# Kernel tuning notes

Hardware: AMD Instinct MI355X
Metric: run time of the kernel (lower is better)

Reference implementation:

```python
"""Hybrid bidirectional encoder trunk: DEPTH layers of a single gated parallel-branch mixer sub-layer.

Each layer: h_n = RMSNorm(h); one combined input projection of h_n whose columns are split into
  * branch A (windowed GQA, 8 q heads / 2 kv heads, head_dim 64, |i-j| <= 128 band, per-head sink logit,
    partial rotary on first 16 dims of each head, theta 500000) plus its SiLU gate path (512),
  * branch B (FNet-style Fourier mixing on 4 channel groups of 128: Re(FFT2 over (positions, group channels)),
    orthonormal scaling, then a per-group linear map) plus its SiLU gate path (512),
  * two per-channel sigmoid merge gates of width D_MODEL (one per branch).
Each branch output (times SiLU gate) is projected to D_MODEL, the projections are merged by the sigmoid gates,
then one output projection and a residual add. Then a Gemma-3n style per-layer input embedding is added:
  h += (p[i] @ W_pe) * sigmoid(RMSNorm(h) @ W_pg).
A final RMSNorm is applied. The same weights are used for two request groups.

Inputs:  x_prompt (BATCH, SEQ, D_MODEL), x_sample (DEC_BATCH, DEC_SEQ, D_MODEL),
         p_prompt (DEPTH, BATCH, SEQ, PLE_DIM), p_sample (DEPTH, DEC_BATCH, DEC_SEQ, PLE_DIM), weights.
Outputs: (y_prompt (BATCH, SEQ, D_MODEL), y_sample (DEC_BATCH, DEC_SEQ, D_MODEL)).
"""
import math
import jax, jax.numpy as jnp
from jax import lax
import numpy as np

D_MODEL = 1024
BATCH = 16
SEQ = 4096
DEPTH = 4
DEC_BATCH = 4
DEC_SEQ = 8192

N_HEADS = 8
N_KV_HEADS = 2
HEAD_DIM = 64
ATT_WIDTH = N_HEADS * HEAD_DIM
KV_WIDTH = N_KV_HEADS * HEAD_DIM
WINDOW = 128
BLOCK = 128
ROPE_DIM = HEAD_DIM // 4
ROPE_THETA = 500000.0
F_GROUPS = 4
F_GROUP_DIM = 128
F_WIDTH = F_GROUPS * F_GROUP_DIM
PLE_DIM = 256
EPS = 1e-6

SPLITS = [ATT_WIDTH, KV_WIDTH, KV_WIDTH, ATT_WIDTH, F_WIDTH, F_WIDTH, D_MODEL, D_MODEL]
IN_WIDTH = sum(SPLITS)
SPLIT_IDX = list(np.cumsum(SPLITS)[:-1])


def rmsnorm(x, g):
    xf = x.astype(jnp.float32)
    y = xf * lax.rsqrt(jnp.mean(xf * xf, axis=-1, keepdims=True) + EPS)
    return (y * g.astype(jnp.float32)).astype(x.dtype)


def partial_rope(x, pos):
    half = ROPE_DIM // 2
    inv_freq = ROPE_THETA ** (-jnp.arange(0, ROPE_DIM, 2, dtype=jnp.float32) / ROPE_DIM)
    ang = pos.astype(jnp.float32)[:, None] * inv_freq[None, :]
    cos = jnp.cos(ang)[None, :, None, :].astype(x.dtype)
    sin = jnp.sin(ang)[None, :, None, :].astype(x.dtype)
    x1 = x[..., :half]
    x2 = x[..., half:ROPE_DIM]
    return jnp.concatenate([x1 * cos - x2 * sin, x2 * cos + x1 * sin, x[..., ROPE_DIM:]], axis=-1)


def band_attention(q, k, v, sink):
    B, S = q.shape[0], q.shape[1]
    nb = S // BLOCK
    R = N_HEADS // N_KV_HEADS
    qb = q.reshape(B, nb, BLOCK, N_KV_HEADS, R, HEAD_DIM)
    pad = ((0, 0), (BLOCK, BLOCK), (0, 0), (0, 0))
    kp = jnp.pad(k, pad).reshape(B, nb + 2, BLOCK, N_KV_HEADS, HEAD_DIM)
    vp = jnp.pad(v, pad).reshape(B, nb + 2, BLOCK, N_KV_HEADS, HEAD_DIM)
    kw = jnp.concatenate([kp[:, :-2], kp[:, 1:-1], kp[:, 2:]], axis=2)
    vw = jnp.concatenate([vp[:, :-2], vp[:, 1:-1], vp[:, 2:]], axis=2)
    s = jnp.einsum('bnqgrd,bnkgd->bngrqk', qb, kw).astype(jnp.float32) * (1.0 / math.sqrt(HEAD_DIM))
    qi = jnp.arange(BLOCK)[:, None]
    ki = jnp.arange(3 * BLOCK)[None, :]
    rel = ki - BLOCK - qi
    jpos = jnp.arange(nb)[:, None, None] * BLOCK + (ki - BLOCK)[None]
    valid = (jnp.abs(rel)[None] <= WINDOW) & (jpos >= 0) & (jpos < S)
    s = jnp.where(valid[None, :, None, None], s, -1e30)
    sk = sink.astype(jnp.float32).reshape(N_KV_HEADS, R)[None, None, :, :, None, None]
    m = jnp.maximum(jnp.max(s, axis=-1, keepdims=True), sk)
    e = jnp.exp(s - m)
    pr = (e / (jnp.sum(e, axis=-1, keepdims=True) + jnp.exp(sk - m))).astype(v.dtype)
    o = jnp.einsum('bngrqk,bnkgd->bnqgrd', pr, vw)
    return o.reshape(B, S, ATT_WIDTH)


def fourier_mix(u, w_fmix):
    B, S = u.shape[0], u.shape[1]
    ug = u.reshape(B, S, F_GROUPS, F_GROUP_DIM).astype(jnp.float32)
    f = jnp.real(jnp.fft.fft2(ug, axes=(1, 3), norm='ortho')).astype(u.dtype)
    y = jnp.einsum('bsgc,gcd->bsgd', f, w_fmix)
    return y.reshape(B, S, F_WIDTH)


def trunk(x, p, ln1, w_in, sink, w_fmix, w_ao, w_fo, w_out, w_pe, ln_pg, w_pg, ln_f):
    B, S, _ = x.shape
    pos = jnp.arange(S)
    h = x
    for i in range(DEPTH):
        hn = rmsnorm(h, ln1[i])
        z = hn @ w_in[i]
        q, k, v, ga, uf, gf, mga, mgf = jnp.split(z, SPLIT_IDX, axis=-1)
        q = partial_rope(q.reshape(B, S, N_HEADS, HEAD_DIM), pos)
        k = partial_rope(k.reshape(B, S, N_KV_HEADS, HEAD_DIM), pos)
        v = v.reshape(B, S, N_KV_HEADS, HEAD_DIM)
        a = band_attention(q, k, v, sink[i]) * jax.nn.silu(ga)
        f = fourier_mix(uf, w_fmix[i]) * jax.nn.silu(gf)
        merged = jax.nn.sigmoid(mga) * (a @ w_ao[i]) + jax.nn.sigmoid(mgf) * (f @ w_fo[i])
        h = h + merged @ w_out[i]
        gate = jax.nn.sigmoid(rmsnorm(h, ln_pg[i]) @ w_pg[i])
        h = h + (p[i].astype(h.dtype) @ w_pe[i]) * gate
    return rmsnorm(h, ln_f)


def setup_inputs(seed: int = 0) -> dict:
    key = jax.random.key(seed)
    ks = jax.random.split(key, 16)
    f32 = jnp.float32
    nrm = lambda k, shape, scale: jax.random.normal(k, shape, f32) * scale
    return {
        "x_prompt": nrm(ks[0], (BATCH, SEQ, D_MODEL), 1.0),
        "x_sample": nrm(ks[1], (DEC_BATCH, DEC_SEQ, D_MODEL), 1.0),
        "p_prompt": nrm(ks[2], (DEPTH, BATCH, SEQ, PLE_DIM), 1.0),
        "p_sample": nrm(ks[3], (DEPTH, DEC_BATCH, DEC_SEQ, PLE_DIM), 1.0),
        "ln1": 1.0 + nrm(ks[4], (DEPTH, D_MODEL), 0.01),
        "w_in": nrm(ks[5], (DEPTH, D_MODEL, IN_WIDTH), D_MODEL ** -0.5),
        "sink": nrm(ks[6], (DEPTH, N_HEADS), 0.5),
        "w_fmix": nrm(ks[7], (DEPTH, F_GROUPS, F_GROUP_DIM, F_GROUP_DIM), F_GROUP_DIM ** -0.5),
        "w_ao": nrm(ks[8], (DEPTH, ATT_WIDTH, D_MODEL), ATT_WIDTH ** -0.5),
        "w_fo": nrm(ks[9], (DEPTH, F_WIDTH, D_MODEL), F_WIDTH ** -0.5),
        "w_out": nrm(ks[10], (DEPTH, D_MODEL, D_MODEL), 0.5 * D_MODEL ** -0.5),
        "w_pe": nrm(ks[11], (DEPTH, PLE_DIM, D_MODEL), 0.5 * PLE_DIM ** -0.5),
        "ln_pg": 1.0 + nrm(ks[12], (DEPTH, D_MODEL), 0.01),
        "w_pg": nrm(ks[13], (DEPTH, D_MODEL, D_MODEL), D_MODEL ** -0.5),
        "ln_f": 1.0 + nrm(ks[14], (D_MODEL,), 0.01),
    }


def reference(x_prompt, x_sample, p_prompt, p_sample, ln1, w_in, sink, w_fmix, w_ao, w_fo,
              w_out, w_pe, ln_pg, w_pg, ln_f):
    y_prompt = trunk(x_prompt, p_prompt, ln1, w_in, sink, w_fmix, w_ao, w_fo, w_out, w_pe, ln_pg, w_pg, ln_f)
    y_sample = trunk(x_sample, p_sample, ln1, w_in, sink, w_fmix, w_ao, w_fo, w_out, w_pe, ln_pg, w_pg, ln_f)
    return (y_prompt, y_sample)
```

## Files before the change

kernel.hip:

```cpp
#include <hip/hip_runtime.h>
#include <hip/hip_cooperative_groups.h>
#include <cstdio>
#include <cstdint>
namespace cg = cooperative_groups;

#define LAS __attribute__((address_space(3)))
typedef _Float16 h16;
typedef _Float16 h16x8 __attribute__((ext_vector_type(8)));
typedef _Float16 h16x4 __attribute__((ext_vector_type(4)));
typedef _Float16 h16x2 __attribute__((ext_vector_type(2)));
typedef float f32x4 __attribute__((ext_vector_type(4)));
typedef float f32x2 __attribute__((ext_vector_type(2)));
typedef float f32x16 __attribute__((ext_vector_type(16)));
typedef short v4i16_t __attribute__((ext_vector_type(4)));

constexpr int DM = 1024, DEPTH = 4, ZW = 4352, PLE = 256;
constexpr int C_Q = 0, C_K = 512, C_V = 640, C_GA = 768, C_UF = 1280, C_GF = 1792, C_MGA = 2304, C_MGF = 3328;
constexpr int MG_MAX = 65536;
constexpr float EPS = 1e-6f;
constexpr size_t LW_IN = 0, LW_AO = LW_IN + (size_t)ZW * DM, LW_FO = LW_AO + (size_t)DM * 512, LW_OUT = LW_FO + (size_t)DM * 512,
                 LW_PG = LW_OUT + (size_t)DM * DM, LW_PE = LW_PG + (size_t)DM * DM, LW_FM = LW_PE + (size_t)DM * PLE, LW_SZ = LW_FM + 4 * 128 * 128;
constexpr size_t WS_Z = 0;
constexpr size_t WS_G = WS_Z + (size_t)MG_MAX * ZW * 2;
constexpr size_t WS_HA = WS_G + (size_t)MG_MAX * 2048;
// ... 136 lines not shown
__device__ __forceinline__ h16x8 pack8(f32x4 a, f32x4 b) { h16x8 o; o[0] = (h16)a[0]; o[1] = (h16)a[1]; o[2] = (h16)a[2]; o[3] = (h16)a[3]; o[4] = (h16)b[0]; o[5] = (h16)b[1]; o[6] = (h16)b[2]; o[7] = (h16)b[3]; return o; }
struct EpiZ { h16* z; const float* part; bool dry;
    __device__ __forceinline__ void operator()(const Acc& acc, const Unit& u, int wr, int wc, int fr, int fq) const {
        EPI_ROWS( const float rs = rstd_from(part, r); EPI_COLS( if (!dry) *(h16x8*)(z + (size_t)r * ZW + c) = pack8(v0 * rs, v1 * rs); ) )
    } };
struct EpiD1 { h16* z; bool dry;
    __device__ __forceinline__ void operator()(const Acc& acc, const Unit& u, int wr, int wc, int fr, int fq) const {
        EPI_ROWS( EPI_COLS( h16x8* p = (h16x8*)(z + (size_t)r * ZW + C_MGA + c); const h16x8 gte = *p; h16x8 o;
            _Pragma("unroll") for (int i = 0; i < 4; ++i) { o[i] = (h16)(v0[i] * sigm((float)gte[i])); o[4 + i] = (h16)(v1[i] * sigm((float)gte[4 + i])); } if (!dry) *p = o; ) )
    } };
struct EpiD2 { h16* z; bool dry;
    __device__ __forceinline__ void operator()(const Acc& acc, const Unit& u, int wr, int wc, int fr, int fq) const {
        EPI_ROWS( EPI_COLS( h16x8* p = (h16x8*)(z + (size_t)r * ZW + C_MGA + c); const h16x8 t1 = *p; const h16x8 gte = *(const h16x8*)(z + (size_t)r * ZW + C_MGF + c); h16x8 o;
            _Pragma("unroll") for (int i = 0; i < 4; ++i) { o[i] = (h16)((float)t1[i] + v0[i] * sigm((float)gte[i])); o[4 + i] = (h16)((float)t1[4 + i] + v1[i] * sigm((float)gte[4 + i])); } if (!dry) *p = o; ) )
    } };
struct EpiE { const float* hsrc; float* out; h16* z; float* part; bool dry;
    __device__ __forceinline__ void operator()(const Acc& acc, const Unit& u, int wr, int wc, int fr, int fq) const {
        EPI_ROWS( float ss = 0.f;
            EPI_COLS( const f32x4* hp = (const f32x4*)(hsrc + (size_t)r * DM + c); const f32x4 a = hp[0] + v0, b = hp[1] + v1; f32x4* op = (f32x4*)(out + (size_t)r * DM + c); if (!dry) { op[0] = a; op[1] = b;
                *(h16x8*)(z + (size_t)r * ZW + C_MGF + c) = pack8(a, b); } ss += (a[0] * a[0] + a[1] * a[1]) + (a[2] * a[2] + a[3] * a[3]) + (b[0] * b[0] + b[1] * b[1]) + (b[2] * b[2] + b[3] * b[3]); )
            ss += __shfl_xor(ss, 16); ss += __shfl_xor(ss, 32); if (fq == 0 && !dry) part[(size_t)r * 16 + u.pn * 4 + wc] = ss; )
    } };
struct EpiF1 { h16* z; const float* part; bool dry;
    __device__ __forceinline__ void operator()(const Acc& acc, const Unit& u, int wr, int wc, int fr, int fq) const {
        EPI_ROWS( const float rs = rstd_from(part, r); EPI_COLS( h16x8 o;
            _Pragma("unroll") for (int i = 0; i < 4; ++i) { o[i] = (h16)sigm(v0[i] * rs); o[4 + i] = (h16)sigm(v1[i] * rs); } if (!dry) *(h16x8*)(z + (size_t)r * ZW + C_MGA + c) = o; ) )
    } };
struct EpiF2 { float* out; const h16* z; h16* ha; float* part; bool dry;
    __device__ __forceinline__ void operator()(const Acc& acc, const Unit& u, int wr, int wc, int fr, int fq) const {
        EPI_ROWS( float ss = 0.f;
            EPI_COLS( const h16x8 gt = *(const h16x8*)(z + (size_t)r * ZW + C_MGA + c); f32x4* op = (f32x4*)(out + (size_t)r * DM + c); f32x4 a = op[0], b = op[1];
                _Pragma("unroll") for (int i = 0; i < 4; ++i) { a[i] += v0[i] * (float)gt[i]; b[i] += v1[i] * (float)gt[4 + i]; } if (!dry) { op[0] = a; op[1] = b;
                *(h16x8*)(ha + (size_t)r * DM + c) = pack8(a, b); } ss += (a[0] * a[0] + a[1] * a[1]) + (a[2] * a[2] + a[3] * a[3]) + (b[0] * b[0] + b[1] * b[1]) + (b[2] * b[2] + b[3] * b[3]); )
            ss += __shfl_xor(ss, 16); ss += __shfl_xor(ss, 32); if (fq == 0 && !dry) part[(size_t)r * 16 + u.pn * 4 + wc] = ss; )
    } };
}

struct Args { const float* in[15]; float* out; unsigned char* ws; int step_lo, step_hi, probe, pad; };
struct Grp { int B, S, M, N1; const float* x; const float* p; float* out; size_t p_lstride; };

__device__ __forceinline__ h16x8 ld8(const h16* p) { return *(const h16x8*)p; }
__device__ __forceinline__ h16x4 ld4(const h16* p) { return *(const h16x4*)p; }
__device__ __forceinline__ h16x4 tr4(const LAS unsigned char* p) { return __builtin_bit_cast(h16x4, __builtin_amdgcn_ds_read_tr16_b64_v4i16((LAS v4i16_t*)p)); }
__device__ __forceinline__ h16x8 cat8(h16x4 a, h16x4 b) { return (h16x8){a[0], a[1], a[2], a[3], b[0], b[1], b[2], b[3]}; }
__device__ __forceinline__ h16x8 pack_lo(const f32x16& v) { h16x8 o; _Pragma("unroll") for (int i = 0; i < 8; ++i) o[i] = (h16)v[i]; return o; }
__device__ __forceinline__ h16x8 pack_hi(const f32x16& v) { h16x8 o; _Pragma("unroll") for (int i = 0; i < 8; ++i) o[i] = (h16)v[8 + i]; return o; }
#define MFMA32(a, b, c) __builtin_amdgcn_mfma_f32_32x32x16_f16(a, b, c, 0, 0, 0)


#define XB_TMO      128
#define XB_XCNT(j)  (256  + 64 * (j))
#define XB_XSUB(j)  (1280 + 64 * (j))
#define XB_XGEN(j)  (2304 + 64 * (j))
#define XB_TOP      3328
#define XB_TOPGEN   3392
#define XB_SPIN_CAP (1u << 22)
__device__ __forceinline__ unsigned xb_ld(unsigned* p)              { return __hip_atomic_load(p, __ATOMIC_RELAXED, __HIP_MEMORY_SCOPE_AGENT); }
__device__ __forceinline__ unsigned xb_add(unsigned* p, unsigned v) { return __hip_atomic_fetch_add(p, v, __ATOMIC_RELAXED, __HIP_MEMORY_SCOPE_AGENT); }
__device__ __forceinline__ unsigned xb_xcc_id() { return (unsigned)__builtin_amdgcn_s_getreg((3 << 11) | 20) & 0xFu; }
#define XB_SPIN(cond, bar) do { unsigned _sp = 0; while (cond) { __builtin_amdgcn_s_sleep(1); \
    if ((++_sp & 255u) == 0u) { if (xb_ld(&(bar)[XB_TMO])) break; if (_sp > XB_SPIN_CAP) { atomicAdd(&(bar)[XB_TMO], 1u); break; } } } } while (0)
struct XcdBarrier { unsigned* bar; unsigned x; volatile LAS unsigned* st; };
// ... 78 lines not shown
    }
    const int gt = blockIdx.x * 512 + tid, NGT = GRID * 512;
    const float invf[8] = {1.0f, 0.19392274f, 0.03760603f, 0.0072926646f, 0.0014142136f, 0.0002742482f, 5.3182957e-05f, 1.0313385e-05f};
    f32x2* rope = (f32x2*)(a.ws + WS_ROPE);
#pragma unroll 1
    for (int i = gt; i < 8192 * 8; i += NGT) { const int pos = i >> 3, j = i & 7;
        float fq = 1.0f; _Pragma("unroll") for (int q = 0; q < 8; ++q) if (j == q) fq = invf[q];
        const float ang = (float)pos * fq; double rev = (double)ang * 0.15915494309189535; rev -= rint(rev);
        float s, c; sincospif((float)(2.0 * rev), &s, &c); rope[i] = (f32x2){c, s}; }
    h16* t1a = (h16*)(a.ws + WS_T1A);
#pragma unroll 1
    for (int i = gt; i < 256 * 128; i += NGT) { const int n = i >> 7, c = i & 127, d = n & 127; float s, co; sincospif((float)((d * c) & 127) * (2.0f / 128.0f), &s, &co);
        t1a[i] = (h16)((n < 128 ? co : -s) * 0.08838834764831845f); }
    {   h16* t = (h16*)(a.ws + WS_T1B64);
#pragma unroll 1
        for (int i = gt; i < 128 * 128; i += NGT) { const int row = i >> 7, col = i & 127, k1 = row & 63, s1 = col & 63; float s, co; sincospif((float)((k1 * s1) & 63) * (2.0f / 64.0f), &s, &co);
            const float v = (row < 64) ? (col < 64 ? co : s) : (col < 64 ? -s : co); t[i] = (h16)(v * 0.125f); } }
    {   h16* t = (h16*)(a.ws + WS_T1B128);
#pragma unroll 1
        for (int i = gt; i < 256 * 256; i += NGT) { const int row = i >> 8, col = i & 255, k1 = row & 127, s1 = col & 127; float s, co; sincospif((float)((k1 * s1) & 127) * (2.0f / 128.0f), &s, &co);
            const float v = (row < 128) ? (col < 128 ? co : s) : (col < 128 ? -s : co); t[i] = (h16)(v * 0.08838834764831845f); } }
    {   h16* t = (h16*)(a.ws + WS_T2);
#pragma unroll 1
        for (int i = gt; i < 64 * 128; i += NGT) { const int k2 = i >> 7, col = i & 127, s2 = col & 63; float s, co; sincospif((float)((k2 * s2) & 63) * (2.0f / 64.0f), &s, &co);
            t[i] = (h16)((col < 64 ? co : s) * 0.125f); } }
    {   f32x2* t = (f32x2*)(a.ws + WS_TW64);
#pragma unroll 1
        for (int i = gt; i < 64 * 64; i += NGT) { const int k1 = i >> 6, s2 = i & 63; float s, co; sincospif((float)(k1 * s2) * (2.0f / 4096.0f), &s, &co); t[i] = (f32x2){co, s}; } }
    {   f32x2* t = (f32x2*)(a.ws + WS_TW128);
#pragma unroll 1
        for (int i = gt; i < 128 * 64; i += NGT) { const int k1 = i >> 6, s2 = i & 63; float s, co; sincospif((float)(k1 * s2) * (2.0f / 8192.0f), &s, &co); t[i] = (f32x2){co, s}; } }
}

__device__ __forceinline__ void group_start(const Grp& G, h16* ha, float* part2) {
    int tid_ = threadIdx.x; asm volatile("" : "+v"(tid_));
    const int lane = tid_ & 63, gw = blockIdx.x * 8 + (tid_ >> 6), NGW = GRID * 8;
// ... 2 lines not shown
        const f32x4* xr = (const f32x4*)(G.x + (size_t)r * DM) + lane; float ss = 0.f;
#pragma unroll
        for (int j = 0; j < 4; ++j) { const f32x4 v = xr[64 * j]; ss += (v[0] * v[0] + v[1] * v[1]) + (v[2] * v[2] + v[3] * v[3]);
            h16x4 o = {(h16)v[0], (h16)v[1], (h16)v[2], (h16)v[3]}; *((h16x4*)(ha + (size_t)r * DM) + lane + 64 * j) = o; }
#pragma unroll
        for (int o = 1; o < 64; o <<= 1) ss += __shfl_xor(ss, o);
        if (lane < 16) part2[(size_t)r * 16 + lane] = (lane == 0) ? ss : 0.f;
    }
}
__device__ __forceinline__ void convert_p(const Grp& G, int layer, h16* p16) {
    const f32x4* src = (const f32x4*)(G.p + (size_t)layer * G.p_lstride); const size_t n4 = (size_t)G.M * PLE / 4;
    int tid_ = threadIdx.x; asm volatile("" : "+v"(tid_));
#pragma unroll 1
    for (size_t i = (size_t)blockIdx.x * 512 + tid_; i < n4; i += (size_t)GRID * 512) { const f32x4 v = src[i]; h16x4 o = {(h16)v[0], (h16)v[1], (h16)v[2], (h16)v[3]}; ((h16x4*)p16)[i] = o; }
}
__device__ __forceinline__ void final_norm(const Grp& G, const float* part2, const float* lnf) {
    int tid_ = threadIdx.x; asm volatile("" : "+v"(tid_));
    const int lane = tid_ & 63, gw = blockIdx.x * 8 + (tid_ >> 6), NGW = GRID * 8;
#pragma unroll 1
    for (int r = gw; r < G.M; r += NGW) {
        const float rs = pg8::rstd_from(part2, r);
        f32x4* xr = (f32x4*)(G.out + (size_t)r * DM) + lane;
#pragma unroll
        for (int j = 0; j < 4; ++j) { const f32x4 w = ((const f32x4*)lnf)[lane + 64 * j]; xr[64 * j] = xr[64 * j] * rs * w; }
    }
}

constexpr int KS_STRIDE = 144, VS_STRIDE = 192, KS_BYTES = 384 * KS_STRIDE;
__device__ __forceinline__ void attn_unit(LAS unsigned char* lds, h16* z, h16* obase, int ostride, const f32x2* rope, const float* sink, int S, int b, int nb, int g) {
    int tid_ = threadIdx.x; asm volatile("" : "+v"(tid_));
    const int tid = tid_, lane = tid & 63, wid = tid >> 6, l31 = lane & 31, hi = lane >> 5;
    LAS unsigned char* Ks = lds; LAS unsigned char* Vs = lds + KS_BYTES;
    const int kb0 = nb * 128 - 128;
    const size_t rowbase = (size_t)b * S;
#pragma unroll
    for (int i = 0; i < 3; ++i) { const int item = tid + 512 * i, kk = item >> 2, c4 = item & 3, pos = kb0 + kk;
        h16x8 v0 = {}, v1 = {};
        if (pos >= 0 && pos < S) { const h16* src = z + (rowbase + pos) * ZW + C_K + g * 64 + c4 * 16; v0 = ld8(src); v1 = ld8(src + 8);
            if (c4 == 0) { const f32x2* rp = rope + (size_t)pos * 8; h16x8 o0, o1;
// ... 41 lines not shown
#pragma unroll
            for (int j = 0; j < 16; ++j) { const float p = __builtin_amdgcn_exp2f(st[j] - mnew); st[j] = p; ps += p; }
            lrun = lrun * alpha + ps;
#pragma unroll
            for (int j = 0; j < 16; ++j) { o0[j] *= alpha; o1[j] *= alpha; }
            const h16x8 pk0 = pack_lo(st), pk1 = pack_hi(st);
            const LAS unsigned char* vp = Vs + (32 * t + 4 * hi + q4) * VS_STRIDE + (16 * blk + 4 * p4) * 2;
#pragma unroll
            for (int u = 0; u < 2; ++u) {
                const h16x8 va0 = cat8(tr4(vp + (16 * u) * VS_STRIDE), tr4(vp + (16 * u + 8) * VS_STRIDE));
                const h16x8 va1 = cat8(tr4(vp + (16 * u) * VS_STRIDE + 64), tr4(vp + (16 * u + 8) * VS_STRIDE + 64));
                o0 = MFMA32(va0, u ? pk1 : pk0, o0); o1 = MFMA32(va1, u ? pk1 : pk0, o1);
            }
        }
        const float ltot = lrun + __shfl_xor(lrun, 32), inv = 1.0f / ltot;
        const h16* garow = z + (rowbase + qi) * ZW + C_GA + head * 64;
#pragma unroll
        for (int mb = 0; mb < 2; ++mb)
#pragma unroll
            for (int jg = 0; jg < 4; ++jg) { const int d = 32 * mb + 8 * jg + 4 * hi; const h16x4 gv = ld4(garow + d); h16x4 o;
                _Pragma("unroll") for (int e = 0; e < 4; ++e) { const float ga = (float)gv[e]; const float ov = (mb ? o1[4 * jg + e] : o0[4 * jg + e]) * inv; o[e] = (h16)(ov * ga * sigm(ga)); }
                *(h16x4*)(obase + (rowbase + qi) * ostride + head * 64 + d) = o; }
    }
    __syncthreads();
}

template <int N1>
__device__ __forceinline__ void f1_unit(LAS unsigned char* lds, const h16* z, h16* Gb, const h16* t1a, const h16* t1b, const f32x2* tw, int S, int b, int s2) {
    constexpr int US = 1040, NRB = N1 / 32;
    int tid_ = threadIdx.x; asm volatile("" : "+v"(tid_));
    const int tid = tid_, lane = tid & 63, wid = tid >> 6, l31 = lane & 31, hi = lane >> 5;
    const size_t rowbase = (size_t)b * S;
#pragma unroll
    for (int i = 0; i < N1 / 8; ++i) { const int item = tid + 512 * i, s1 = item >> 6, ch = item & 63;
        *(LAS h16x8*)(lds + s1 * US + ch * 16) = ld8(z + (rowbase + 64 * s1 + s2) * ZW + C_UF + ch * 8); }
    __syncthreads();
#pragma unroll 1
    for (int dbi = 0; dbi < 2; ++dbi) {
        const int db = wid * 2 + dbi, g = db >> 2, dq = db & 3;
        h16x8 Xs[2][NRB][2];
#pragma unroll
        for (int part = 0; part < 2; ++part) {
            h16x8 bf[8];
#pragma unroll
            for (int ks = 0; ks < 8; ++ks) bf[ks] = ld8(t1a + (size_t)(part * 128 + dq * 32 + l31) * 128 + 16 * ks + 8 * hi);
#pragma unroll
            for (int rb = 0; rb < NRB; ++rb) { f32x16 acc = {};
                const LAS unsigned char* up = lds + (rb * 32 + l31) * US + (g * 128 + 8 * hi) * 2;
#pragma unroll
                for (int ks = 0; ks < 8; ++ks) acc = MFMA32(*(const LAS h16x8*)(up + ks * 32), bf[ks], acc);
                Xs[part][rb][0] = pack_lo(acc); Xs[part][rb][1] = pack_hi(acc); }
        }
#pragma unroll 1
        for (int kb = 0; kb < NRB; ++kb) {
            f32x16 aR = {}, aI = {};
            const h16* wR = t1b + (size_t)(kb * 32 + l31) * (2 * N1) + 4 * hi; const h16* wI = wR + (size_t)N1 * (2 * N1);
#pragma unroll
            for (int part = 0; part < 2; ++part)
#pragma unroll
                for (int rb = 0; rb < NRB; ++rb)
#pragma unroll
                    for (int t = 0; t < 2; ++t) { const int co = part * N1 + rb * 32 + 16 * t;
                        aR = MFMA32(Xs[part][rb][t], cat8(ld4(wR + co), ld4(wR + co + 8)), aR);
                        aI = MFMA32(Xs[part][rb][t], cat8(ld4(wI + co), ld4(wI + co + 8)), aI);
                        if (N1 == 128 && t == 1) __builtin_amdgcn_sched_barrier(0); }
            const int k1 = kb * 32 + l31; const f32x2 cs = tw[k1 * 64 + s2];
            h16* grow = Gb + (rowbase + (size_t)k1 * 64 + s2) * 1024 + g * 256 + dq * 32 + 4 * hi;
#pragma unroll
            for (int jg = 0; jg < 4; ++jg) { h16x4 orr, oi;
                _Pragma("unroll") for (int e = 0; e < 4; ++e) { const float gr = aR[4 * jg + e], gi = aI[4 * jg + e]; orr[e] = (h16)(gr * cs[0] + gi * cs[1]); oi[e] = (h16)(gi * cs[0] - gr * cs[1]); }
                *(h16x4*)(grow + 8 * jg) = orr; *(h16x4*)(grow + 128 + 8 * jg) = oi; }
        }
    }
    __syncthreads();
}

__device__ __forceinline__ void f2_unit(LAS unsigned char* lds, h16* z, const h16* Gb, const h16* wfm, const h16x8 (&bt2)[8], int S, int N1, int b, int k1) {
    constexpr int GS = 2112;
    int tid_ = threadIdx.x; asm volatile("" : "+v"(tid_));
    const int tid = tid_, lane = tid & 63, wid = tid >> 6, l31 = lane & 31, hi = lane >> 5;
    const int blk = (lane >> 4) & 1, q4 = (lane & 15) >> 2, p4 = lane & 3;
    const size_t rowbase = (size_t)b * S;
    const h16* gsrc = Gb + (rowbase + (size_t)k1 * 64) * 1024;
#pragma unroll
    for (int i = 0; i < 16; ++i) { const int item = tid + 512 * i, s2 = item >> 7, ch = item & 127;
        *(LAS h16x8*)(lds + s2 * GS + ch * 16) = ld8(gsrc + (size_t)s2 * 1024 + ch * 8); }
    __syncthreads();
// ... 4 lines not shown
#pragma unroll
        for (int kk = 0; kk < 8; ++kk) { const int part = kk >> 2, ks = kk & 3;
            const LAS unsigned char* ap = lds + (16 * ks + 8 * hi + q4) * GS + (g * 256 + part * 128 + 32 * db + 16 * blk + 4 * p4) * 2;
            acc = MFMA32(cat8(tr4(ap), tr4(ap + 4 * GS)), bt2[kk], acc); }
        Ys[db][0] = pack_lo(acc); Ys[db][1] = pack_hi(acc); }
    const int k2 = kb2 * 32 + l31; const size_t trow = rowbase + k1 + (size_t)N1 * k2;
    const h16* gfrow = z + trow * ZW + C_GF + g * 128; h16* frow = z + trow * ZW + C_UF + g * 128;
    const h16* wg = wfm + (size_t)g * 128 * 128;
#pragma unroll 1
    for (int ob = 0; ob < 4; ++ob) { f32x16 acc = {};
        const h16* wr = wg + (size_t)(ob * 32 + l31) * 128 + 4 * hi;
#pragma unroll
        for (int db = 0; db < 4; ++db)
#pragma unroll
            for (int t = 0; t < 2; ++t) { const int co = 32 * db + 16 * t; acc = MFMA32(cat8(ld4(wr + co), ld4(wr + co + 8)), Ys[db][t], acc); }
#pragma unroll
        for (int jg = 0; jg < 4; ++jg) { const int d = 32 * ob + 8 * jg + 4 * hi; const h16x4 gv = ld4(gfrow + d); h16x4 o;
            _Pragma("unroll") for (int e = 0; e < 4; ++e) { const float gf = (float)gv[e]; o[e] = (h16)(acc[4 * jg + e] * gf * sigm(gf)); }
            *(h16x4*)(frow + d) = o; }
    }
    __syncthreads();
}

#ifndef PHM
#define PHM 0xFFFF
#endif
#ifndef PROBE_MASK
#define PROBE_MASK 0
#endif
constexpr int STEPS_PER_GROUP = 2 + DEPTH * 6;
constexpr int N_STEPS = 1 + 2 * STEPS_PER_GROUP;

__global__ void __launch_bounds__(512, 2) fwd_megakernel(Args args) {
    extern __shared__ __attribute__((aligned(16))) unsigned char lds_raw[];
    LAS unsigned char* lds = (LAS unsigned char*)lds_raw;
    cg::grid_group grid = cg::this_grid();
    unsigned char* ws = args.ws;
    h16* z = (h16*)(ws + WS_Z); h16* Gb = (h16*)(ws + WS_G); h16* ha = (h16*)(ws + WS_HA); h16* p16 = (h16*)(ws + WS_P16);
    float* part1 = (float*)(ws + WS_PART1); float* part2 = (float*)(ws + WS_PART2);
    const h16* Wb = (const h16*)(ws + WS_W);
    const f32x2* rope = (const f32x2*)(ws + WS_ROPE);
    const int Gsz = GRID, cid = blockIdx.x;
    volatile LAS unsigned* bst = (volatile LAS unsigned*)(lds + LDS_CTL_OFF);
    if (threadIdx.x < 16) bst[threadIdx.x] = 0u;
    __syncthreads();
    const XcdBarrier xbar = xcd_barrier_post((unsigned*)(ws + WS_BAR), bst);

    for (int step = args.step_lo; step < args.step_hi; ++step) {
        if (step > args.step_lo) { if (step == 1) grid.sync(); else xcd_barrier(xbar); if (args.probe & 128) xcd_barrier(xbar); }
        if (step == 0) { if (PHM & 256) prologue(args, lds); __syncthreads(); continue; }
        const int gi = (step - 1) / STEPS_PER_GROUP, ls = (step - 1) % STEPS_PER_GROUP;
        Grp G;
        if (gi == 0) { G.B = 16; G.S = 4096; G.N1 = 64; G.x = args.in[0]; G.p = args.in[2]; G.out = args.out; G.p_lstride = (size_t)16 * 4096 * PLE; }
        else { G.B = 4; G.S = 8192; G.N1 = 128; G.x = args.in[1]; G.p = args.in[3]; G.out = args.out + (size_t)16 * 4096 * DM; G.p_lstride = (size_t)4 * 8192 * PLE; }
        G.M = G.B * G.S;
        if (ls == 0) { if (PHM & 512) group_start(G, ha, part2); continue; }
        if (ls == STEPS_PER_GROUP - 1) { if (PHM & 1024) final_norm(G, part2, args.in[14]); continue; }
        const int layer = (ls - 1) / 6, ph = (ls - 1) % 6;
        const h16* wl = Wb + (size_t)layer * LW_SZ;
        pg8::StaticOrder<ZW / 256> SOA; pg8::StaticOrder<DM / 256> SO;
        const int pb = args.probe;
        if (ph == 0 && (PHM & 1)) {
            pg8::Gemm gm{ha, DM, wl + LW_IN, G.M, ZW, DM}; SOA.init(G.M, Gsz, cid);
            const int nrep = (pb & 1) ? 2 : 1;
            for (int rep = 0; rep < nrep; ++rep) { pg8::EpiZ E{z, part2, rep < nrep - 1}; pg8::gemm_phase(lds, gm, SOA, E); }
        } else if (ph == 1 && (PHM & 2)) {
            const int nblk = G.S / 128, lgb = (G.S == 4096) ? 5 : 6, nA = G.B * nblk * 2;
            const float* sink = args.in[6] + layer * 8;
            if (pb & 2) for (int u = cid; u < nA; u += Gsz) { const int g = u & 1, nb = (u >> 1) & (nblk - 1), b = (u >> 1) >> lgb; attn_unit(lds, z, Gb, 1024, rope, sink, G.S, b, nb, g); }
            if (PHM & 64) for (int u = cid; u < nA; u += Gsz) { const int g = u & 1, nb = (u >> 1) & (nblk - 1), b = (u >> 1) >> lgb; attn_unit(lds, z, z, ZW, rope, sink, G.S, b, nb, g); }
            const int nF = G.B * 64;
            const h16* t1a = (const h16*)(ws + WS_T1A);
            const int nrep = (pb & 4) ? 2 : 1;
            for (int rep = 0; rep < nrep; ++rep) {
            if (G.N1 == 64 && (PHM & 128)) { const h16* t1b = (const h16*)(ws + WS_T1B64); const f32x2* tw = (const f32x2*)(ws + WS_TW64);
                for (int u = cid; u < nF; u += Gsz) f1_unit<64>(lds, z, Gb, t1a, t1b, tw, G.S, u >> 6, u & 63); }
            else if (PHM & 2048) { const h16* t1b = (const h16*)(ws + WS_T1B128); const f32x2* tw = (const f32x2*)(ws + WS_TW128);
                for (int u = cid; u < nF; u += Gsz) f1_unit<128>(lds, z, Gb, t1a, t1b, tw, G.S, u >> 6, u & 63); }
            }
        } else if (ph == 2 && (PHM & 4)) {
            convert_p(G, layer, p16);
            const h16* t2 = (const h16*)(ws + WS_T2);
            int tid_ = threadIdx.x; asm volatile("" : "+v"(tid_));
            const int lane = tid_ & 63, wid = tid_ >> 6, kb2 = wid & 1;
            h16x8 bt2[8];
#pragma unroll
            for (int kk = 0; kk < 8; ++kk) bt2[kk] = ld8(t2 + (size_t)(kb2 * 32 + (lane & 31)) * 128 + (kk >> 2) * 64 + 16 * (kk & 3) + 8 * (lane >> 5));
            const int nU = G.B * G.N1;
            const int nrep = (pb & 8) ? 2 : 1;
            for (int rep = 0; rep < nrep; ++rep)
            for (int u = cid; u < nU; u += Gsz) f2_unit(lds, z, Gb, wl + LW_FM, bt2, G.S, G.N1, u >> (G.N1 == 64 ? 6 : 7), u & (G.N1 - 1));
        } else if (ph == 3 && (PHM & 8)) {
            SO.init(G.M, Gsz, cid);
            const int nrep = (pb & 16) ? 2 : 1;
            for (int rep = 0; rep < nrep; ++rep) { const bool dry = rep < nrep - 1;
            { pg8::Gemm gm{z + C_Q, ZW, wl + LW_AO, G.M, DM, 512}; pg8::EpiD1 E{z, dry}; pg8::gemm_phase(lds, gm, SO, E); }
            { pg8::Gemm gm{z + C_UF, ZW, wl + LW_FO, G.M, DM, 512}; pg8::EpiD2 E{z, dry}; pg8::gemm_phase(lds, gm, SO, E); } }
        } else if (ph == 4 && (PHM & 16)) {
            SO.init(G.M, Gsz, cid);
            const int nrep = (pb & 32) ? 2 : 1;
            for (int rep = 0; rep < nrep; ++rep) {
            pg8::Gemm gm{z + C_MGA, ZW, wl + LW_OUT, G.M, DM, DM}; pg8::EpiE E{layer == 0 ? G.x : (const float*)G.out, G.out, z, part1, rep < nrep - 1}; pg8::gemm_phase(lds, gm, SO, E); }
        } else if (ph == 5 && (PHM & 32)) {
            SO.init(G.M, Gsz, cid);
            const int nrep = (pb & 64) ? 2 : 1;
            for (int rep = 0; rep < nrep; ++rep) { const bool dry = rep < nrep - 1;
            { pg8::Gemm gm{z + C_MGF, ZW, wl + LW_PG, G.M, DM, DM}; pg8::EpiF1 E{z, part1, dry}; pg8::gemm_phase(lds, gm, SO, E); }
            { pg8::Gemm gm{p16, PLE, wl + LW_PE, G.M, DM, PLE}; pg8::EpiF2 E{G.out, z, ha, part2, dry}; pg8::gemm_phase(lds, gm, SO, E); } }
        }
    }
}

extern "C" void kernel_launch(void* const* d_in, const int* in_sizes, int n_in, void* d_out, int out_size, void* d_ws, size_t ws_size, hipStream_t stream) {
    static int grid = 0;
    if (grid == 0) {
        if (n_in != 15 || ws_size < WS_END) { fprintf(stderr, "kernel_launch: need 15 inputs and %zu bytes of workspace (got %d, %zu)\n", (size_t)WS_END, n_in, ws_size); grid = -1; return; }
        int dev = 0, cus = 0, per_cu = 0;
        (void)hipGetDevice(&dev); (void)hipDeviceGetAttribute(&cus, hipDeviceAttributeMultiprocessorCount, dev);
        if (hipFuncSetAttribute((const void*)fwd_megakernel, hipFuncAttributeMaxDynamicSharedMemorySize, LDS_BYTES) != hipSuccess) { fprintf(stderr, "kernel_launch: hipFuncSetAttribute failed\n"); grid = -1; return; }
        if (hipOccupancyMaxActiveBlocksPerMultiprocessor(&per_cu, (const void*)fwd_megakernel, 512, LDS_BYTES) != hipSuccess || per_cu < 1) { fprintf(stderr, "kernel_launch: occupancy query says %d\n", per_cu); per_cu = 1; }
        (void)hipGetLastError();
        if (cus < GRID) { fprintf(stderr, "kernel_launch: built for %d CUs, device has %d\n", GRID, cus); grid = -1; return; }
        grid = GRID;
// ... 11 lines not shown
```

Measured before the change: 12.88 ms.

## Keep residual in fp16, stage FFT table in LDS, widen epilogue stores

The fp32 residual stream in the output buffer is dropped. The residual now lives only in the fp16 ha/z buffers, and final_norm reads ha to write the fp32 output. The Fourier first stage is split into two work units per position, one per pair of channel groups, and uses a halved cos/sin table staged in LDS. It uses negated inputs instead of a full 2x2 block table. Several epilogues use permlane32_swap to emit 16-byte stores instead of 8-byte ones. Together these cut global traffic, at the risk of extra fp16 rounding in the residual accumulation.

```diff
diff --git a/kernel.hip b/kernel.hip
--- a/kernel.hip
+++ b/kernel.hip
@@ -174,11 +174,13 @@
         EPI_ROWS( EPI_COLS( h16x8* p = (h16x8*)(z + (size_t)r * ZW + C_MGA + c); const h16x8 t1 = *p; const h16x8 gte = *(const h16x8*)(z + (size_t)r * ZW + C_MGF + c); h16x8 o;
             _Pragma("unroll") for (int i = 0; i < 4; ++i) { o[i] = (h16)((float)t1[i] + v0[i] * sigm((float)gte[i])); o[4 + i] = (h16)((float)t1[4 + i] + v1[i] * sigm((float)gte[4 + i])); } if (!dry) *p = o; ) )
     } };
-struct EpiE { const float* hsrc; float* out; h16* z; float* part; bool dry;
+struct EpiE { const h16* ha; h16* z; float* part; bool dry;
     __device__ __forceinline__ void operator()(const Acc& acc, const Unit& u, int wr, int wc, int fr, int fq) const {
         EPI_ROWS( float ss = 0.f;
-            EPI_COLS( const f32x4* hp = (const f32x4*)(hsrc + (size_t)r * DM + c); const f32x4 a = hp[0] + v0, b = hp[1] + v1; f32x4* op = (f32x4*)(out + (size_t)r * DM + c); if (!dry) { op[0] = a; op[1] = b;
-                *(h16x8*)(z + (size_t)r * ZW + C_MGF + c) = pack8(a, b); } ss += (a[0] * a[0] + a[1] * a[1]) + (a[2] * a[2] + a[3] * a[3]) + (b[0] * b[0] + b[1] * b[1]) + (b[2] * b[2] + b[3] * b[3]); )
+            EPI_COLS( const h16x8 hv = *(const h16x8*)(ha + (size_t)r * DM + c); f32x4 a, b;
+                _Pragma("unroll") for (int i = 0; i < 4; ++i) { a[i] = (float)hv[i] + v0[i]; b[i] = (float)hv[4 + i] + v1[i]; }
+                if (!dry) *(h16x8*)(z + (size_t)r * ZW + C_MGF + c) = pack8(a, b);
+                ss += (a[0] * a[0] + a[1] * a[1]) + (a[2] * a[2] + a[3] * a[3]) + (b[0] * b[0] + b[1] * b[1]) + (b[2] * b[2] + b[3] * b[3]); )
             ss += __shfl_xor(ss, 16); ss += __shfl_xor(ss, 32); if (fq == 0 && !dry) part[(size_t)r * 16 + u.pn * 4 + wc] = ss; )
     } };
 struct EpiF1 { h16* z; const float* part; bool dry;
@@ -186,12 +188,13 @@
         EPI_ROWS( const float rs = rstd_from(part, r); EPI_COLS( h16x8 o;
             _Pragma("unroll") for (int i = 0; i < 4; ++i) { o[i] = (h16)sigm(v0[i] * rs); o[4 + i] = (h16)sigm(v1[i] * rs); } if (!dry) *(h16x8*)(z + (size_t)r * ZW + C_MGA + c) = o; ) )
     } };
-struct EpiF2 { float* out; const h16* z; h16* ha; float* part; bool dry;
+struct EpiF2 { const h16* z; h16* ha; float* part; bool dry;
     __device__ __forceinline__ void operator()(const Acc& acc, const Unit& u, int wr, int wc, int fr, int fq) const {
         EPI_ROWS( float ss = 0.f;
-            EPI_COLS( const h16x8 gt = *(const h16x8*)(z + (size_t)r * ZW + C_MGA + c); f32x4* op = (f32x4*)(out + (size_t)r * DM + c); f32x4 a = op[0], b = op[1];
-                _Pragma("unroll") for (int i = 0; i < 4; ++i) { a[i] += v0[i] * (float)gt[i]; b[i] += v1[i] * (float)gt[4 + i]; } if (!dry) { op[0] = a; op[1] = b;
-                *(h16x8*)(ha + (size_t)r * DM + c) = pack8(a, b); } ss += (a[0] * a[0] + a[1] * a[1]) + (a[2] * a[2] + a[3] * a[3]) + (b[0] * b[0] + b[1] * b[1]) + (b[2] * b[2] + b[3] * b[3]); )
+            EPI_COLS( const h16x8 gt = *(const h16x8*)(z + (size_t)r * ZW + C_MGA + c); const h16x8 hv = *(const h16x8*)(z + (size_t)r * ZW + C_MGF + c); f32x4 a, b;
+                _Pragma("unroll") for (int i = 0; i < 4; ++i) { a[i] = (float)hv[i] + v0[i] * (float)gt[i]; b[i] = (float)hv[4 + i] + v1[i] * (float)gt[4 + i]; }
+                if (!dry) *(h16x8*)(ha + (size_t)r * DM + c) = pack8(a, b);
+                ss += (a[0] * a[0] + a[1] * a[1]) + (a[2] * a[2] + a[3] * a[3]) + (b[0] * b[0] + b[1] * b[1]) + (b[2] * b[2] + b[3] * b[3]); )
             ss += __shfl_xor(ss, 16); ss += __shfl_xor(ss, 32); if (fq == 0 && !dry) part[(size_t)r * 16 + u.pn * 4 + wc] = ss; )
     } };
 }
@@ -206,6 +209,10 @@
 __device__ __forceinline__ h16x8 pack_lo(const f32x16& v) { h16x8 o; _Pragma("unroll") for (int i = 0; i < 8; ++i) o[i] = (h16)v[i]; return o; }
 __device__ __forceinline__ h16x8 pack_hi(const f32x16& v) { h16x8 o; _Pragma("unroll") for (int i = 0; i < 8; ++i) o[i] = (h16)v[8 + i]; return o; }
 #define MFMA32(a, b, c) __builtin_amdgcn_mfma_f32_32x32x16_f16(a, b, c, 0, 0, 0)
+__device__ __forceinline__ void widen16(f32x16& v) { _Pragma("unroll") for (int jp = 0; jp < 2; ++jp) _Pragma("unroll") for (int e = 0; e < 4; ++e) {
+    auto r = __builtin_amdgcn_permlane32_swap(__float_as_uint(v[8 * jp + e]), __float_as_uint(v[8 * jp + 4 + e]), false, false); v[8 * jp + e] = __uint_as_float(r[0]); v[8 * jp + 4 + e] = __uint_as_float(r[1]); } }
+__device__ __forceinline__ h16x8 neg8(h16x8 v) { typedef unsigned u32x4 __attribute__((ext_vector_type(4))); u32x4 u = __builtin_bit_cast(u32x4, v); u = u ^ 0x80008000u; return __builtin_bit_cast(h16x8, u); }
+__device__ __forceinline__ h16x4 lds4(const LAS unsigned char* p) { return *(const LAS h16x4*)p; }
 
 
 #define XB_TMO      128
@@ -314,12 +321,12 @@
         t1a[i] = (h16)((n < 128 ? co : -s) * 0.08838834764831845f); }
     {   h16* t = (h16*)(a.ws + WS_T1B64);
 #pragma unroll 1
-        for (int i = gt; i < 128 * 128; i += NGT) { const int row = i >> 7, col = i & 127, k1 = row & 63, s1 = col & 63; float s, co; sincospif((float)((k1 * s1) & 63) * (2.0f / 64.0f), &s, &co);
-            const float v = (row < 64) ? (col < 64 ? co : s) : (col < 64 ? -s : co); t[i] = (h16)(v * 0.125f); } }
+        for (int i = gt; i < 64 * 128; i += NGT) { const int k1 = i >> 7, col = i & 127, s1 = col & 63; float s, co; sincospif((float)((k1 * s1) & 63) * (2.0f / 64.0f), &s, &co);
+            t[i] = (h16)((col < 64 ? co : s) * 0.125f); } }
     {   h16* t = (h16*)(a.ws + WS_T1B128);
 #pragma unroll 1
-        for (int i = gt; i < 256 * 256; i += NGT) { const int row = i >> 8, col = i & 255, k1 = row & 127, s1 = col & 127; float s, co; sincospif((float)((k1 * s1) & 127) * (2.0f / 128.0f), &s, &co);
-            const float v = (row < 128) ? (col < 128 ? co : s) : (col < 128 ? -s : co); t[i] = (h16)(v * 0.08838834764831845f); } }
+        for (int i = gt; i < 128 * 256; i += NGT) { const int k1 = i >> 8, col = i & 255, s1 = col & 127; float s, co; sincospif((float)((k1 * s1) & 127) * (2.0f / 128.0f), &s, &co);
+            t[i] = (h16)((col < 128 ? co : s) * 0.08838834764831845f); } }
     {   h16* t = (h16*)(a.ws + WS_T2);
 #pragma unroll 1
         for (int i = gt; i < 64 * 128; i += NGT) { const int k2 = i >> 7, col = i & 127, s2 = col & 63; float s, co; sincospif((float)((k2 * s2) & 63) * (2.0f / 64.0f), &s, &co);
@@ -352,15 +359,15 @@
 #pragma unroll 1
     for (size_t i = (size_t)blockIdx.x * 512 + tid_; i < n4; i += (size_t)GRID * 512) { const f32x4 v = src[i]; h16x4 o = {(h16)v[0], (h16)v[1], (h16)v[2], (h16)v[3]}; ((h16x4*)p16)[i] = o; }
 }
-__device__ __forceinline__ void final_norm(const Grp& G, const float* part2, const float* lnf) {
+__device__ __forceinline__ void final_norm(const Grp& G, const h16* ha, const float* part2, const float* lnf) {
     int tid_ = threadIdx.x; asm volatile("" : "+v"(tid_));
     const int lane = tid_ & 63, gw = blockIdx.x * 8 + (tid_ >> 6), NGW = GRID * 8;
 #pragma unroll 1
     for (int r = gw; r < G.M; r += NGW) {
         const float rs = pg8::rstd_from(part2, r);
-        f32x4* xr = (f32x4*)(G.out + (size_t)r * DM) + lane;
-#pragma unroll
-        for (int j = 0; j < 4; ++j) { const f32x4 w = ((const f32x4*)lnf)[lane + 64 * j]; xr[64 * j] = xr[64 * j] * rs * w; }
+        f32x4* xr = (f32x4*)(G.out + (size_t)r * DM) + lane; const h16x4* hr = (const h16x4*)(ha + (size_t)r * DM) + lane;
+#pragma unroll
+        for (int j = 0; j < 4; ++j) { const f32x4 w = ((const f32x4*)lnf)[lane + 64 * j]; const h16x4 hv = hr[64 * j]; xr[64 * j] = (f32x4){(float)hv[0], (float)hv[1], (float)hv[2], (float)hv[3]} * rs * w; }
     }
 }
 
@@ -432,63 +439,78 @@
             }
         }
         const float ltot = lrun + __shfl_xor(lrun, 32), inv = 1.0f / ltot;
-        const h16* garow = z + (rowbase + qi) * ZW + C_GA + head * 64;
+        const h16* garow = z + (rowbase + qi) * ZW + C_GA + head * 64 + 8 * hi;
+        h16* orow = obase + (rowbase + qi) * ostride + head * 64 + 8 * hi;
+        widen16(o0); widen16(o1);
 #pragma unroll
         for (int mb = 0; mb < 2; ++mb)
 #pragma unroll
-            for (int jg = 0; jg < 4; ++jg) { const int d = 32 * mb + 8 * jg + 4 * hi; const h16x4 gv = ld4(garow + d); h16x4 o;
-                _Pragma("unroll") for (int e = 0; e < 4; ++e) { const float ga = (float)gv[e]; const float ov = (mb ? o1[4 * jg + e] : o0[4 * jg + e]) * inv; o[e] = (h16)(ov * ga * sigm(ga)); }
-                *(h16x4*)(obase + (rowbase + qi) * ostride + head * 64 + d) = o; }
-    }
-    __syncthreads();
-}
-
+            for (int jp = 0; jp < 2; ++jp) { const int d = 32 * mb + 16 * jp; const h16x8 gv = ld8(garow + d); h16x8 o;
+                _Pragma("unroll") for (int e = 0; e < 8; ++e) { const float ga = (float)gv[e]; const float ov = (mb ? o1[8 * jp + e] : o0[8 * jp + e]) * inv; o[e] = (h16)(ov * ga * sigm(ga)); }
+                *(h16x8*)(orow + d) = o; }
+    }
+    __syncthreads();
+}
+
+template <int N1> struct F1Geo { static constexpr int US = 528, TS = 4 * N1 + 8, TOFF = N1 * US; };
 template <int N1>
-__device__ __forceinline__ void f1_unit(LAS unsigned char* lds, const h16* z, h16* Gb, const h16* t1a, const h16* t1b, const f32x2* tw, int S, int b, int s2) {
-    constexpr int US = 1040, NRB = N1 / 32;
+__device__ __forceinline__ void f1_load_table(LAS unsigned char* lds, const h16* tcs) {
+    int tid_ = threadIdx.x; asm volatile("" : "+v"(tid_));
+    constexpr int CPR = N1 / 4;
+#pragma unroll
+    for (int i = 0; i < N1 * CPR / 512; ++i) { const int item = tid_ + 512 * i, row = item / CPR, ch = item % CPR; const h16x8 v = ld8(tcs + (size_t)row * 2 * N1 + ch * 8);
+        LAS unsigned char* d = lds + F1Geo<N1>::TOFF + row * F1Geo<N1>::TS + ch * 16;
+        *(LAS h16x4*)d = (h16x4){v[0], v[1], v[2], v[3]}; *(LAS h16x4*)(d + 8) = (h16x4){v[4], v[5], v[6], v[7]}; }
+    __syncthreads();
+}
+template <int N1>
+__device__ __forceinline__ void f1_unit(LAS unsigned char* lds, const h16* z, h16* Gb, const h16* t1a, const f32x2* tw, int S, int b, int s2, int gp) {
+    constexpr int US = F1Geo<N1>::US, TS = F1Geo<N1>::TS, NRB = N1 / 32;
     int tid_ = threadIdx.x; asm volatile("" : "+v"(tid_));
     const int tid = tid_, lane = tid & 63, wid = tid >> 6, l31 = lane & 31, hi = lane >> 5;
     const size_t rowbase = (size_t)b * S;
 #pragma unroll
-    for (int i = 0; i < N1 / 8; ++i) { const int item = tid + 512 * i, s1 = item >> 6, ch = item & 63;
-        *(LAS h16x8*)(lds + s1 * US + ch * 16) = ld8(z + (rowbase + 64 * s1 + s2) * ZW + C_UF + ch * 8); }
-    __syncthreads();
-#pragma unroll 1
-    for (int dbi = 0; dbi < 2; ++dbi) {
-        const int db = wid * 2 + dbi, g = db >> 2, dq = db & 3;
-        h16x8 Xs[2][NRB][2];
-#pragma unroll
-        for (int part = 0; part < 2; ++part) {
-            h16x8 bf[8];
-#pragma unroll
-            for (int ks = 0; ks < 8; ++ks) bf[ks] = ld8(t1a + (size_t)(part * 128 + dq * 32 + l31) * 128 + 16 * ks + 8 * hi);
-#pragma unroll
-            for (int rb = 0; rb < NRB; ++rb) { f32x16 acc = {};
-                const LAS unsigned char* up = lds + (rb * 32 + l31) * US + (g * 128 + 8 * hi) * 2;
-#pragma unroll
-                for (int ks = 0; ks < 8; ++ks) acc = MFMA32(*(const LAS h16x8*)(up + ks * 32), bf[ks], acc);
-                Xs[part][rb][0] = pack_lo(acc); Xs[part][rb][1] = pack_hi(acc); }
-        }
-#pragma unroll 1
-        for (int kb = 0; kb < NRB; ++kb) {
-            f32x16 aR = {}, aI = {};
-            const h16* wR = t1b + (size_t)(kb * 32 + l31) * (2 * N1) + 4 * hi; const h16* wI = wR + (size_t)N1 * (2 * N1);
-#pragma unroll
-            for (int part = 0; part < 2; ++part)
-#pragma unroll
-                for (int rb = 0; rb < NRB; ++rb)
-#pragma unroll
-                    for (int t = 0; t < 2; ++t) { const int co = part * N1 + rb * 32 + 16 * t;
-                        aR = MFMA32(Xs[part][rb][t], cat8(ld4(wR + co), ld4(wR + co + 8)), aR);
-                        aI = MFMA32(Xs[part][rb][t], cat8(ld4(wI + co), ld4(wI + co + 8)), aI);
-                        if (N1 == 128 && t == 1) __builtin_amdgcn_sched_barrier(0); }
-            const int k1 = kb * 32 + l31; const f32x2 cs = tw[k1 * 64 + s2];
-            h16* grow = Gb + (rowbase + (size_t)k1 * 64 + s2) * 1024 + g * 256 + dq * 32 + 4 * hi;
-#pragma unroll
-            for (int jg = 0; jg < 4; ++jg) { h16x4 orr, oi;
-                _Pragma("unroll") for (int e = 0; e < 4; ++e) { const float gr = aR[4 * jg + e], gi = aI[4 * jg + e]; orr[e] = (h16)(gr * cs[0] + gi * cs[1]); oi[e] = (h16)(gi * cs[0] - gr * cs[1]); }
-                *(h16x4*)(grow + 8 * jg) = orr; *(h16x4*)(grow + 128 + 8 * jg) = oi; }
-        }
+    for (int i = 0; i < N1 / 16; ++i) { const int item = tid + 512 * i, s1 = item >> 5, ch = item & 31;
+        *(LAS h16x8*)(lds + s1 * US + ch * 16) = ld8(z + (rowbase + 64 * s1 + s2) * ZW + C_UF + gp * 256 + ch * 8); }
+    __syncthreads();
+    const int gl = wid >> 2, dq = wid & 3, g = gp * 2 + gl;
+    h16x8 Xs[2][NRB][2];
+#pragma unroll
+    for (int part = 0; part < 2; ++part) {
+        h16x8 bf[8];
+#pragma unroll
+        for (int ks = 0; ks < 8; ++ks) bf[ks] = ld8(t1a + (size_t)(part * 128 + dq * 32 + l31) * 128 + 16 * ks + 8 * hi);
+#pragma unroll
+        for (int rb = 0; rb < NRB; ++rb) { f32x16 acc = {};
+            const LAS unsigned char* up = lds + (rb * 32 + l31) * US + (gl * 128 + 8 * hi) * 2;
+#pragma unroll
+            for (int ks = 0; ks < 8; ++ks) acc = MFMA32(*(const LAS h16x8*)(up + ks * 32), bf[ks], acc);
+            Xs[part][rb][0] = pack_lo(acc); Xs[part][rb][1] = pack_hi(acc); }
+    }
+    h16x8 XsN[NRB][2];
+#pragma unroll
+    for (int rb = 0; rb < NRB; ++rb) { XsN[rb][0] = neg8(Xs[0][rb][0]); XsN[rb][1] = neg8(Xs[0][rb][1]); }
+#pragma unroll 1
+    for (int kb = 0; kb < NRB; ++kb) {
+        f32x16 aR = {}, aI = {};
+        const LAS unsigned char* trow = lds + F1Geo<N1>::TOFF + (kb * 32 + l31) * TS + 8 * hi;
+#pragma unroll
+        for (int rb = 0; rb < NRB; ++rb)
+#pragma unroll
+            for (int t = 0; t < 2; ++t) { const int co = (rb * 32 + 16 * t) * 2;
+                const h16x8 wc = cat8(lds4(trow + co), lds4(trow + co + 16)), wsn = cat8(lds4(trow + 2 * N1 + co), lds4(trow + 2 * N1 + co + 16));
+                aR = MFMA32(Xs[0][rb][t], wc, aR); aR = MFMA32(Xs[1][rb][t], wsn, aR);
+                aI = MFMA32(Xs[1][rb][t], wc, aI); aI = MFMA32(XsN[rb][t], wsn, aI); }
+        const int k1 = kb * 32 + l31; const f32x2 cs = tw[k1 * 64 + s2];
+        f32x16 gr, gi;
+#pragma unroll
+        for (int j = 0; j < 16; ++j) { gr[j] = aR[j] * cs[0] + aI[j] * cs[1]; gi[j] = aI[j] * cs[0] - aR[j] * cs[1]; }
+        widen16(gr); widen16(gi);
+        h16* grow = Gb + (rowbase + (size_t)k1 * 64 + s2) * 1024 + g * 256 + dq * 32 + 8 * hi;
+#pragma unroll
+        for (int jp = 0; jp < 2; ++jp) { h16x8 orr, oi;
+            _Pragma("unroll") for (int e = 0; e < 8; ++e) { orr[e] = (h16)gr[8 * jp + e]; oi[e] = (h16)gi[8 * jp + e]; }
+            *(h16x8*)(grow + 16 * jp) = orr; *(h16x8*)(grow + 128 + 16 * jp) = oi; }
     }
     __syncthreads();
 }
@@ -523,10 +545,11 @@
         for (int db = 0; db < 4; ++db)
 #pragma unroll
             for (int t = 0; t < 2; ++t) { const int co = 32 * db + 16 * t; acc = MFMA32(cat8(ld4(wr + co), ld4(wr + co + 8)), Ys[db][t], acc); }
-#pragma unroll
-        for (int jg = 0; jg < 4; ++jg) { const int d = 32 * ob + 8 * jg + 4 * hi; const h16x4 gv = ld4(gfrow + d); h16x4 o;
-            _Pragma("unroll") for (int e = 0; e < 4; ++e) { const float gf = (float)gv[e]; o[e] = (h16)(acc[4 * jg + e] * gf * sigm(gf)); }
-            *(h16x4*)(frow + d) = o; }
+        widen16(acc);
+#pragma unroll
+        for (int jp = 0; jp < 2; ++jp) { const int d = 32 * ob + 16 * jp + 8 * hi; const h16x8 gv = ld8(gfrow + d); h16x8 o;
+            _Pragma("unroll") for (int e = 0; e < 8; ++e) { const float gf = (float)gv[e]; o[e] = (h16)(acc[8 * jp + e] * gf * sigm(gf)); }
+            *(h16x8*)(frow + d) = o; }
     }
     __syncthreads();
 }
@@ -555,16 +578,17 @@
     __syncthreads();
     const XcdBarrier xbar = xcd_barrier_post((unsigned*)(ws + WS_BAR), bst);
 
-    for (int step = args.step_lo; step < args.step_hi; ++step) {
-        if (step > args.step_lo) { if (step == 1) grid.sync(); else xcd_barrier(xbar); if (args.probe & 128) xcd_barrier(xbar); }
-        if (step == 0) { if (PHM & 256) prologue(args, lds); __syncthreads(); continue; }
+    if (args.step_lo == 0) { if (PHM & 256) prologue(args, lds); __syncthreads(); grid.sync(); }
+#pragma unroll 1
+    for (int step = (args.step_lo < 1 ? 1 : args.step_lo); step < args.step_hi; ++step) {
+        if (step > 1) { xcd_barrier(xbar); if (args.probe & 128) xcd_barrier(xbar); }
         const int gi = (step - 1) / STEPS_PER_GROUP, ls = (step - 1) % STEPS_PER_GROUP;
         Grp G;
         if (gi == 0) { G.B = 16; G.S = 4096; G.N1 = 64; G.x = args.in[0]; G.p = args.in[2]; G.out = args.out; G.p_lstride = (size_t)16 * 4096 * PLE; }
         else { G.B = 4; G.S = 8192; G.N1 = 128; G.x = args.in[1]; G.p = args.in[3]; G.out = args.out + (size_t)16 * 4096 * DM; G.p_lstride = (size_t)4 * 8192 * PLE; }
         G.M = G.B * G.S;
         if (ls == 0) { if (PHM & 512) group_start(G, ha, part2); continue; }
-        if (ls == STEPS_PER_GROUP - 1) { if (PHM & 1024) final_norm(G, part2, args.in[14]); continue; }
+        if (ls == STEPS_PER_GROUP - 1) { if (PHM & 1024) final_norm(G, ha, part2, args.in[14]); continue; }
         const int layer = (ls - 1) / 6, ph = (ls - 1) % 6;
         const h16* wl = Wb + (size_t)layer * LW_SZ;
         pg8::StaticOrder<ZW / 256> SOA; pg8::StaticOrder<DM / 256> SO;
@@ -578,15 +602,13 @@
             const float* sink = args.in[6] + layer * 8;
             if (pb & 2) for (int u = cid; u < nA; u += Gsz) { const int g = u & 1, nb = (u >> 1) & (nblk - 1), b = (u >> 1) >> lgb; attn_unit(lds, z, Gb, 1024, rope, sink, G.S, b, nb, g); }
             if (PHM & 64) for (int u = cid; u < nA; u += Gsz) { const int g = u & 1, nb = (u >> 1) & (nblk - 1), b = (u >> 1) >> lgb; attn_unit(lds, z, z, ZW, rope, sink, G.S, b, nb, g); }
-            const int nF = G.B * 64;
+            const int nF = G.B * 128;
             const h16* t1a = (const h16*)(ws + WS_T1A);
             const int nrep = (pb & 4) ? 2 : 1;
-            for (int rep = 0; rep < nrep; ++rep) {
-            if (G.N1 == 64 && (PHM & 128)) { const h16* t1b = (const h16*)(ws + WS_T1B64); const f32x2* tw = (const f32x2*)(ws + WS_TW64);
-                for (int u = cid; u < nF; u += Gsz) f1_unit<64>(lds, z, Gb, t1a, t1b, tw, G.S, u >> 6, u & 63); }
-            else if (PHM & 2048) { const h16* t1b = (const h16*)(ws + WS_T1B128); const f32x2* tw = (const f32x2*)(ws + WS_TW128);
-                for (int u = cid; u < nF; u += Gsz) f1_unit<128>(lds, z, Gb, t1a, t1b, tw, G.S, u >> 6, u & 63); }
-            }
+            if (G.N1 == 64 && (PHM & 128)) { const f32x2* tw = (const f32x2*)(ws + WS_TW64); f1_load_table<64>(lds, (const h16*)(ws + WS_T1B64));
+                for (int rep = 0; rep < nrep; ++rep) for (int u = cid; u < nF; u += Gsz) f1_unit<64>(lds, z, Gb, t1a, tw, G.S, u >> 7, (u >> 1) & 63, u & 1); }
+            else if (PHM & 2048) { const f32x2* tw = (const f32x2*)(ws + WS_TW128); f1_load_table<128>(lds, (const h16*)(ws + WS_T1B128));
+                for (int rep = 0; rep < nrep; ++rep) for (int u = cid; u < nF; u += Gsz) f1_unit<128>(lds, z, Gb, t1a, tw, G.S, u >> 7, (u >> 1) & 63, u & 1); }
         } else if (ph == 2 && (PHM & 4)) {
             convert_p(G, layer, p16);
             const h16* t2 = (const h16*)(ws + WS_T2);
@@ -609,13 +631,13 @@
             SO.init(G.M, Gsz, cid);
             const int nrep = (pb & 32) ? 2 : 1;
             for (int rep = 0; rep < nrep; ++rep) {
-            pg8::Gemm gm{z + C_MGA, ZW, wl + LW_OUT, G.M, DM, DM}; pg8::EpiE E{layer == 0 ? G.x : (const float*)G.out, G.out, z, part1, rep < nrep - 1}; pg8::gemm_phase(lds, gm, SO, E); }
+            pg8::Gemm gm{z + C_MGA, ZW, wl + LW_OUT, G.M, DM, DM}; pg8::EpiE E{ha, z, part1, rep < nrep - 1}; pg8::gemm_phase(lds, gm, SO, E); }
         } else if (ph == 5 && (PHM & 32)) {
             SO.init(G.M, Gsz, cid);
             const int nrep = (pb & 64) ? 2 : 1;
             for (int rep = 0; rep < nrep; ++rep) { const bool dry = rep < nrep - 1;
             { pg8::Gemm gm{z + C_MGF, ZW, wl + LW_PG, G.M, DM, DM}; pg8::EpiF1 E{z, part1, dry}; pg8::gemm_phase(lds, gm, SO, E); }
-            { pg8::Gemm gm{p16, PLE, wl + LW_PE, G.M, DM, PLE}; pg8::EpiF2 E{G.out, z, ha, part2, dry}; pg8::gemm_phase(lds, gm, SO, E); } }
+            { pg8::Gemm gm{p16, PLE, wl + LW_PE, G.M, DM, PLE}; pg8::EpiF2 E{z, ha, part2, dry}; pg8::gemm_phase(lds, gm, SO, E); } }
         }
     }
 }
```

Result: faster. 10.81 ms (-16.0%).
